# Kernel optimization log

Hardware: AMD Instinct MI355X
Metric: run time of the kernel (lower is better)

## Reference

```python
"""One inference step of a hybrid decoder trunk (RetNet retention || HGRN2 gated linear recurrence, gated merge, SwiGLU FFN).

Each layer:  h = RMSNorm(x);  one combined input projection h @ w_in whose columns are partitioned into
  retention q,k (RET_HEADS x RET_DK), v and swish gate (RET_HEADS x RET_DV),
  HGRN2 query, forget logits (HG_HEADS x HG_DK), input and output gate (HG_HEADS x HG_DV),
  two per-channel merge-gate logits (D_MODEL each).
  Retention (rotary q/k, per-head decay gamma_h = 1 - 2^(-5-h), chunkwise recurrent form) -> per-head RMSNorm -> swish gate -> w_ret_out (to D_MODEL).
  HGRN2 (f = lb + (1-lb) sigmoid(z), S_t = diag(f_t) S_{t-1} + (1-f_t) i_t^T, o_t = S_t^T q_t, chunkwise form) -> per-head RMSNorm -> swish gate -> w_hgrn_out (to D_MODEL).
  merged = sigmoid(g_a) * y_ret + sigmoid(g_b) * y_hgrn;  x = x + merged @ w_out
  x = x + SwiGLU(RMSNorm(x));  final RMSNorm after the trunk.

Inputs:
  x_prompt   (BATCH, SEQ, D_MODEL)          new sequences, positions 0..SEQ-1
  x_sample   (DEC_BATCH, DEC_SEQ, D_MODEL)  new tokens at positions PAST_LEN..PAST_LEN+DEC_SEQ-1
  state_ret  (DEPTH, DEC_BATCH, RET_HEADS, RET_DK, RET_DV)  retention state after PAST_LEN tokens
  state_hgrn (DEPTH, DEC_BATCH, HG_HEADS, HG_DK, HG_DV)     HGRN2 state after PAST_LEN tokens
  weights stacked along a leading DEPTH axis.
Outputs (tuple):
  y_prompt          (BATCH, SEQ, D_MODEL)
  y_sample          (DEC_BATCH, DEC_SEQ, D_MODEL)
  state_ret_prompt  (DEPTH, BATCH, RET_HEADS, RET_DK, RET_DV)
  state_hgrn_prompt (DEPTH, BATCH, HG_HEADS, HG_DK, HG_DV)
  state_ret_sample  (DEPTH, DEC_BATCH, RET_HEADS, RET_DK, RET_DV)
  state_hgrn_sample (DEPTH, DEC_BATCH, HG_HEADS, HG_DK, HG_DV)
"""
import math
import jax, jax.numpy as jnp
from jax import lax
import numpy as np

D_MODEL = 2048
BATCH = 4
SEQ = 2048
DEPTH = 1
DEC_BATCH = 128
DEC_SEQ = 1
PAST_LEN = 16384

RET_HEADS = 8
RET_DK = 128
RET_DV = 256
RET_QK = RET_HEADS * RET_DK
RET_V = RET_HEADS * RET_DV
RET_CHUNK = 128
ROPE_BASE = 10000.0
HG_HEADS = 8
HG_DK = 128
HG_DV = 128
HG_K = HG_HEADS * HG_DK
HG_V = HG_HEADS * HG_DV
HG_CHUNK = 16
D_FF = -(-8 * D_MODEL // (3 * 256)) * 256
EPS = 1e-6

IN_SIZES = [RET_QK, RET_QK, RET_V, RET_V, HG_K, HG_K, HG_V, HG_V, D_MODEL, D_MODEL]
IN_TOTAL = int(sum(IN_SIZES))
IN_OFFSETS = [int(o) for o in np.cumsum(IN_SIZES)[:-1]]


def rms_norm(x, g):
    xf = x.astype(jnp.float32)
    y = xf * lax.rsqrt(jnp.mean(xf * xf, axis=-1, keepdims=True) + EPS)
    return (y * g.astype(jnp.float32)).astype(x.dtype)


def head_rms(o):
    return o * lax.rsqrt(jnp.mean(o * o, axis=-1, keepdims=True) + EPS)


def to_heads(a, n_heads):
    B, T, _ = a.shape
    return a.reshape(B, T, n_heads, -1).transpose(0, 2, 1, 3).astype(jnp.float32)


def from_heads(a):
    B, H, T, d = a.shape
    return a.transpose(0, 2, 1, 3).reshape(B, T, H * d)


def rotary(x, pos):
    half = x.shape[-1] // 2
    inv_freq = ROPE_BASE ** (-jnp.arange(half, dtype=jnp.float32) / half)
    ang = pos.astype(jnp.float32)[:, None] * inv_freq[None, :]
    cos, sin = jnp.cos(ang), jnp.sin(ang)
    x1, x2 = x[..., :half], x[..., half:]
    return jnp.concatenate([x1 * cos - x2 * sin, x2 * cos + x1 * sin], axis=-1)


def split_chunks(a, n_chunks, c):
    B, H, T, d = a.shape
    return a.reshape(B, H, n_chunks, c, d).transpose(2, 0, 1, 3, 4)


def merge_chunks(a):
    N, B, H, C, d = a.shape
    return a.transpose(1, 2, 0, 3, 4).reshape(B, H, N * C, d)


def retention_chunkwise(q, k, v, s0, log_gamma):
    '''o_n = sum_{m<=n} gamma^(n-m) (q_n . k_m) v_m + carried state; q,k (B,H,T,dk), v (B,H,T,dv), s0 (B,H,dk,dv).'''
    B, H, T, _ = q.shape
    C = math.gcd(T, RET_CHUNK)
    N = T // C
    idx = jnp.arange(C, dtype=jnp.float32)
    diff = idx[:, None] - idx[None, :]
    lg = log_gamma[:, None, None]
    decay_mask = jnp.where(diff >= 0, jnp.exp(jnp.maximum(diff, 0.0) * lg), 0.0)
    q_decay = jnp.exp((idx + 1.0)[None, :] * log_gamma[:, None])[..., None]
    k_decay = jnp.exp((C - 1.0 - idx)[None, :] * log_gamma[:, None])[..., None]
    chunk_decay = jnp.exp(C * log_gamma)[:, None, None]

    def step(S, blk):
        qc, kc, vc = blk
        scores = jnp.einsum('bhnd,bhmd->bhnm', qc, kc) * decay_mask
        o = (jnp.einsum('bhnm,bhme->bhne', scores, vc)
             + jnp.einsum('bhnd,bhde->bhne', qc * q_decay, S))
        S = chunk_decay * S + jnp.einsum('bhmd,bhme->bhde', kc * k_decay, vc)
        return S, o

    S, o = lax.scan(step, s0, (split_chunks(q, N, C), split_chunks(k, N, C), split_chunks(v, N, C)))
    return merge_chunks(o), S


def hgrn2_chunkwise(q, k, logf, v, s0):
    '''S_t = diag(f_t) S_{t-1} + k_t^T v_t, o_t = S_t^T q_t; q,k,logf (B,H,T,dk), v (B,H,T,dv), s0 (B,H,dk,dv).'''
    B, H, T, _ = q.shape
    C = math.gcd(T, HG_CHUNK)
    N = T // C
    pos = jnp.arange(C)
    causal = (pos[:, None] >= pos[None, :])[:, :, None]

    def step(S, blk):
        qc, kc, lfc, vc = blk
        b = jnp.cumsum(lfc, axis=-2)
        rel = jnp.where(causal, b[:, :, :, None, :] - b[:, :, None, :, :], -jnp.inf)
        A = jnp.einsum('bhnd,bhmd,bhnmd->bhnm', qc, kc, jnp.exp(rel))
        o = (jnp.einsum('bhnm,bhme->bhne', A, vc)
             + jnp.einsum('bhnd,bhde->bhne', qc * jnp.exp(b), S))
        b_last = b[:, :, -1:, :]
        S = (jnp.exp(b_last[:, :, 0, :])[..., None] * S
             + jnp.einsum('bhmd,bhme->bhde', kc * jnp.exp(b_last - b), vc))
        return S, o

    blocks = (split_chunks(q, N, C), split_chunks(k, N, C), split_chunks(logf, N, C), split_chunks(v, N, C))
    S, o = lax.scan(step, s0, blocks)
    return merge_chunks(o), S


def decoder_layer(x, pos, s_ret, s_hg, lb, w_in, w_ret_out, w_hgrn_out, w_out,
                  norm_mix, norm_ffn, hgrn_norm, w_ffn_in, w_ffn_out):
    h = rms_norm(x, norm_mix)
    proj = h @ w_in
    rq, rk, rv, rg, hq, hf, hi, hg, ga, gb = jnp.split(proj, IN_OFFSETS, axis=-1)

    log_gamma = jnp.log(1.0 - 2.0 ** (-5.0 - jnp.arange(RET_HEADS, dtype=jnp.float32)))
    q = rotary(to_heads(rq, RET_HEADS), pos)
    k = rotary(to_heads(rk, RET_HEADS), pos) * (RET_DK ** -0.5)
    v = to_heads(rv, RET_HEADS)
    o_r, s_ret_new = retention_chunkwise(q, k, v, s_ret.astype(jnp.float32), log_gamma)
    o_r = from_heads(head_rms(o_r)) * jax.nn.silu(rg.astype(jnp.float32))
    y_a = o_r.astype(x.dtype) @ w_ret_out

    lbh = lb.reshape(HG_HEADS, 1, HG_DK)
    z = to_heads(hf, HG_HEADS)
    logf = jnp.logaddexp(jnp.log(lbh), jnp.log1p(-lbh) + jax.nn.log_sigmoid(z))
    k_in = (1.0 - lbh) * jax.nn.sigmoid(-z)
    qh = jax.nn.silu(to_heads(hq, HG_HEADS))
    o_h, s_hg_new = hgrn2_chunkwise(qh, k_in, logf, to_heads(hi, HG_HEADS), s_hg.astype(jnp.float32))
    o_h = head_rms(o_h) * hgrn_norm.astype(jnp.float32)
    o_h = from_heads(o_h) * jax.nn.silu(hg.astype(jnp.float32))
    y_b = o_h.astype(x.dtype) @ w_hgrn_out

    merged = jax.nn.sigmoid(ga) * y_a + jax.nn.sigmoid(gb) * y_b
    x = x + merged @ w_out

    h2 = rms_norm(x, norm_ffn)
    g, u = jnp.split(h2 @ w_ffn_in, [D_FF], axis=-1)
    x = x + (jax.nn.silu(g) * u) @ w_ffn_out
    return x, s_ret_new, s_hg_new


def setup_inputs(seed: int = 0) -> dict:
    key = jax.random.key(seed)
    ks = jax.random.split(key, 16)
    f32 = jnp.float32
    nrm = lambda k, shape, s: (jax.random.normal(k, shape, f32) * s)
    return {
        'x_prompt': nrm(ks[0], (BATCH, SEQ, D_MODEL), 1.0),
        'x_sample': nrm(ks[1], (DEC_BATCH, DEC_SEQ, D_MODEL), 1.0),
        'state_ret': nrm(ks[2], (DEPTH, DEC_BATCH, RET_HEADS, RET_DK, RET_DV), 0.5),
        'state_hgrn': nrm(ks[3], (DEPTH, DEC_BATCH, HG_HEADS, HG_DK, HG_DV), 0.5),
        'w_in': nrm(ks[4], (DEPTH, D_MODEL, IN_TOTAL), D_MODEL ** -0.5),
        'w_ret_out': nrm(ks[5], (DEPTH, RET_V, D_MODEL), RET_V ** -0.5),
        'w_hgrn_out': nrm(ks[6], (DEPTH, HG_V, D_MODEL), HG_V ** -0.5),
        'w_out': nrm(ks[7], (DEPTH, D_MODEL, D_MODEL), D_MODEL ** -0.5),
        'norm_mix': 1.0 + nrm(ks[8], (DEPTH, D_MODEL), 0.02),
        'norm_ffn': 1.0 + nrm(ks[9], (DEPTH, D_MODEL), 0.02),
        'hgrn_norm': 1.0 + nrm(ks[10], (DEPTH, HG_DV), 0.02),
        'hgrn_lb_logits': nrm(ks[11], (DEPTH + 1, HG_K), 0.5),
        'w_ffn_in': nrm(ks[12], (DEPTH, D_MODEL, 2 * D_FF), D_MODEL ** -0.5),
        'w_ffn_out': nrm(ks[13], (DEPTH, D_FF, D_MODEL), D_FF ** -0.5),
        'norm_final': 1.0 + nrm(ks[14], (D_MODEL,), 0.02),
    }


def reference(x_prompt, x_sample, state_ret, state_hgrn, w_in, w_ret_out, w_hgrn_out, w_out,
              norm_mix, norm_ffn, hgrn_norm, hgrn_lb_logits, w_ffn_in, w_ffn_out, norm_final):
    lower_bounds = jnp.cumsum(jax.nn.softmax(hgrn_lb_logits.astype(jnp.float32), axis=0), axis=0)

    pos_prompt = jnp.arange(x_prompt.shape[1])
    pos_sample = PAST_LEN + jnp.arange(x_sample.shape[1])
    b_prompt = x_prompt.shape[0]

    xp, xs = x_prompt, x_sample
    ret_p, hg_p, ret_s, hg_s = [], [], [], []
    for l in range(DEPTH):
        lw = (w_in[l], w_ret_out[l], w_hgrn_out[l], w_out[l], norm_mix[l], norm_ffn[l],
              hgrn_norm[l], w_ffn_in[l], w_ffn_out[l])
        zr = jnp.zeros((b_prompt, RET_HEADS, RET_DK, RET_DV), jnp.float32)
        zh = jnp.zeros((b_prompt, HG_HEADS, HG_DK, HG_DV), jnp.float32)
        xp, sr, sh = decoder_layer(xp, pos_prompt, zr, zh, lower_bounds[l], *lw)
        ret_p.append(sr.astype(state_ret.dtype))
        hg_p.append(sh.astype(state_hgrn.dtype))
        xs, sr, sh = decoder_layer(xs, pos_sample, state_ret[l], state_hgrn[l], lower_bounds[l], *lw)
        ret_s.append(sr.astype(state_ret.dtype))
        hg_s.append(sh.astype(state_hgrn.dtype))

    y_prompt = rms_norm(xp, norm_final)
    y_sample = rms_norm(xs, norm_final)
    return (y_prompt, y_sample, jnp.stack(ret_p), jnp.stack(hg_p), jnp.stack(ret_s), jnp.stack(hg_s))
```

## Files before the change

### kernel.hip

```cpp
#include <hip/hip_runtime.h>
#include <cstdio>
#include <cstdint>
constexpr int DMODEL = 2048, MROWS = 8320, MPAD = 8448, NIN = 14336, DFF = 5632, NWAVES = 8;
constexpr float EPS = 1e-6f;
constexpr size_t MiB = 1u << 20;
constexpr size_t WS_CTL = 0, CTL_ZERO_BYTES = 1 * MiB;
constexpr size_t WS_WRO = 1 * MiB, WS_WHO = 9 * MiB, WS_WOUT = 13 * MiB, WS_WFI = 21 * MiB, WS_WFO = 65 * MiB, WS_WIN = 87 * MiB;
constexpr size_t WS_XB = 143 * MiB;
constexpr size_t WS_Q = 176 * MiB, WS_K = WS_Q + 8448ull * 1024 * 2, WS_V = 209 * MiB, WS_RG = 242 * MiB, WS_HQ = 275 * MiB, WS_LOGF = WS_HQ + 8448ull * 1024 * 2;
constexpr size_t WS_HI = WS_LOGF + 8448ull * 1024 * 4, WS_HG = WS_HI + 8448ull * 1024 * 2, WS_GA = WS_HG + 8448ull * 1024 * 2, WS_GB = WS_GA + 8448ull * 2048 * 2;
constexpr size_t WS_KVLOC = WS_GB + 8448ull * 2048 * 2;
constexpr size_t WS_HSLOC = WS_KVLOC + 64 * MiB;
constexpr size_t WS_OH = WS_HSLOC + 32 * MiB;
constexpr size_t WS_MISC = WS_OH + 8448ull * 1024 * 2;
constexpr size_t WS_RR1 = WS_MISC, WS_COS = WS_RR1 + 64 * 1024, WS_SIN = WS_COS + 2049 * 64 * 4 + 256, WS_LB = WS_SIN + 2049 * 64 * 4 + 256, WS_BTOT = WS_LB + 4096, WS_END = WS_BTOT + 512 * 128 * 4;
constexpr size_t WS_OR = WS_XB;
constexpr size_t WS_SRT = WS_WIN, WS_SHT = WS_WIN + 32 * MiB;
constexpr size_t WS_YT = WS_KVLOC;
constexpr size_t WS_MG = WS_Q;
constexpr size_t WS_X1B = WS_V;
constexpr size_t WS_ACT = WS_RG;
static_assert(WS_GB + 8448ull * 2048 * 2 == WS_KVLOC && WS_K + 8448ull * 1024 * 2 == WS_V && WS_V + 8448ull * 2048 * 2 == WS_RG && WS_RG + 8448ull * 2048 * 2 == WS_HQ, "map");
static_assert(WS_YT + 8448ull * 2048 * 4 <= WS_OH && WS_ACT + 8448ull * 5632 * 2 <= WS_GA && WS_END <= 541 * MiB, "map2");
constexpr int CW_BAR = 4096;
// ... 444 lines not shown
#pragma unroll
        for (int dt = 0; dt < 8; ++dt) { const bf16x8 af = *(const LAS bf16x8*)&KT[(16 * dt + l15) * TP + 32 * ks + 8 * g];
            acc[dt][0] = MFMA16(af, b0, acc[dt][0]); acc[dt][1] = MFMA16(af, b1, acc[dt][1]); } }
    float* out = (float*)(ws + WS_KVLOC) + (size_t)item * 256 * 128;
#pragma unroll
    for (int dt = 0; dt < 8; ++dt)
#pragma unroll
        for (int et = 0; et < 2; ++et) *(f32x4*)(out + (32 * w + 16 * et + l15) * 128 + 16 * dt + 4 * g) = acc[dt][et];
}
__device__ __forceinline__ void p2_hg_item(Frame& F, int item) {
    unsigned char* ws = F.ws;
    const int sc = item & 15, h = (item >> 4) & 7, b = item >> 7, r0 = b * 2048 + sc * 128;
    const int w = F.wave, l15 = F.lane & 15, g = F.lane >> 4;
    LAS bf16* KT = (LAS bf16*)F.lds; LAS bf16* VT = KT + 128 * TP; LAS float* LQ = (LAS float*)(VT + 128 * TP);
    const float* Z = (const float*)(ws + WS_LOGF); const bf16* HI = (const bf16*)(ws + WS_HI); const float* LB = (const float*)(ws + WS_LB);
    __syncthreads();
    const int d = F.tid & 127, q = F.tid >> 7; const float oml = 1.0f - LB[h * 128 + d];
    float lf[32], kin[32]; float L = 0.f;
#pragma unroll
    for (int i = 0; i < 32; ++i) { const float z = Z[(size_t)(r0 + 32 * q + i) * 1024 + h * 128 + d]; kin[i] = oml / (1.0f + __expf(z)); lf[i] = log1pf(-kin[i]); L += lf[i]; }
    LQ[q * 128 + d] = L;
#pragma unroll
    for (int i = 0; i < 4; ++i) { const int u = F.tid + 512 * i, m = u & 127, e0 = (u >> 7) * 8;
        const v4u a = *(const v4u*)(HI + (size_t)(r0 + m) * 1024 + h * 128 + e0);
#pragma unroll
        for (int j = 0; j < 8; ++j) VT[(e0 + j) * TP + m] = (bf16)((a[j >> 1] >> (16 * (j & 1))) & 0xffffu); }
    __syncthreads();
    float run = 0.f;
#pragma unroll
    for (int q2 = 1; q2 < 4; ++q2) if (q2 > q) run += LQ[q2 * 128 + d];
#pragma unroll
    for (int blk = 3; blk >= 0; --blk) { float v[8];
#pragma unroll
        for (int jj = 7; jj >= 0; --jj) { const int i = 8 * blk + jj; v[jj] = kin[i] * __expf(run); run += lf[i]; }
        *(LAS bf16x8*)&KT[d * TP + 32 * q + 8 * blk] = pack_f8(v); }
    if (q == 0) ((float*)(ws + WS_BTOT))[item * 128 + d] = run;
    __syncthreads();
    f32x4 acc[8];
#pragma unroll
    for (int dt = 0; dt < 8; ++dt) acc[dt] = (f32x4){0.f, 0.f, 0.f, 0.f};
#pragma unroll
    for (int ks = 0; ks < 4; ++ks) { const bf16x8 b0 = *(const LAS bf16x8*)&VT[(16 * w + l15) * TP + 32 * ks + 8 * g];
#pragma unroll
        for (int dt = 0; dt < 8; ++dt) { const bf16x8 af = *(const LAS bf16x8*)&KT[(16 * dt + l15) * TP + 32 * ks + 8 * g]; acc[dt] = MFMA16(af, b0, acc[dt]); } }
    float* out = (float*)(ws + WS_HSLOC) + (size_t)item * 128 * 128;
#pragma unroll
    for (int dt = 0; dt < 8; ++dt) *(f32x4*)(out + (16 * w + l15) * 128 + 16 * dt + 4 * g) = acc[dt];
}
__device__ __forceinline__ void p2_sret_item(Frame& F, const Args& A, int it) {
    unsigned char* ws = F.ws; const int h = it & 7, b = it >> 3, r = 8192 + b;
    LAS float* qs = (LAS float*)F.lds; LAS float* ks = qs + 128; LAS float* vs = ks + 128; LAS float* ored = vs + 256;
    const bf16* Q = (const bf16*)(ws + WS_Q); const bf16* K = (const bf16*)(ws + WS_K); const bf16* V = (const bf16*)(ws + WS_V);
    __syncthreads();
    if (F.tid < 64) { const int d = F.tid; const float cs = ((const float*)(ws + WS_COS))[2048 * 64 + d], sn = ((const float*)(ws + WS_SIN))[2048 * 64 + d];
        const float q1 = bf2f(Q[(size_t)r * 1024 + h * 128 + d]), q2 = bf2f(Q[(size_t)r * 1024 + h * 128 + 64 + d]), k1 = bf2f(K[(size_t)r * 1024 + h * 128 + d]), k2 = bf2f(K[(size_t)r * 1024 + h * 128 + 64 + d]);
        qs[d] = q1 * cs - q2 * sn; qs[d + 64] = q2 * cs + q1 * sn; ks[d] = k1 * cs - k2 * sn; ks[d + 64] = k2 * cs + k1 * sn; }
    else if (F.tid >= 256) { const int e = F.tid - 256; vs[e] = bf2f(V[(size_t)r * 2048 + h * 256 + e]); }
    __syncthreads();
    const float gam = 1.0f - exp2f(-5.0f - (float)h);
    const int e4 = F.tid & 63, dq = F.tid >> 6;
    const float* Sin = A.in[2] + ((size_t)(b * 8 + h) * 128) * 256; float* Sout = F.out + OUT_SRS + ((size_t)(b * 8 + h) * 128) * 256;
    const f32x4 v4 = *(const LAS f32x4*)&vs[4 * e4]; f32x4 o = (f32x4){0.f, 0.f, 0.f, 0.f};
    f32x4 s[16];
#pragma unroll
    for (int i = 0; i < 16; ++i) s[i] = *(const f32x4*)(Sin + (size_t)(16 * dq + i) * 256 + 4 * e4);
#pragma unroll
    for (int i = 0; i < 16; ++i) { const int d = 16 * dq + i; s[i] = s[i] * gam + v4 * ks[d]; *(f32x4*)(Sout + (size_t)d * 256 + 4 * e4) = s[i]; o += s[i] * qs[d]; }
    *(LAS f32x4*)&ored[dq * 256 + 4 * e4] = o;
    __syncthreads();
    if (F.wave == 0) { float oo[4]; float ss = 0.f;
#pragma unroll
        for (int k = 0; k < 4; ++k) { const int e = F.lane + 64 * k; float t = 0.f;
#pragma unroll
            for (int j = 0; j < 8; ++j) t += ored[j * 256 + e];
            oo[k] = t; ss += t * t; }
        const float rr = 1.0f / sqrtf(wave_sum(ss) * (1.0f / 256.0f) + EPS);
        const bf16* RG = (const bf16*)(ws + WS_RG); bf16* OR = (bf16*)(ws + WS_OR);
#pragma unroll
        for (int k = 0; k < 4; ++k) { const size_t ix = (size_t)r * 2048 + h * 256 + F.lane + 64 * k; OR[ix] = (bf16)f2bf(oo[k] * rr * bf2f(RG[ix])); } }
}
__device__ __forceinline__ void p2_shg_item(Frame& F, const Args& A, int it) {
    unsigned char* ws = F.ws; const int h = it & 7, b = it >> 3, r = 8192 + b;
    LAS float* qs = (LAS float*)F.lds; LAS float* fs = qs + 128; LAS float* kn = fs + 128; LAS float* vs = kn + 128; LAS float* ored = vs + 128;
    __syncthreads();
    if (F.tid < 128) { const int d = F.tid; const size_t ix = (size_t)r * 1024 + h * 128 + d; const float z = ((const float*)(ws + WS_LOGF))[ix]; const float lb = ((const float*)(ws + WS_LB))[h * 128 + d];
        const float kin = (1.0f - lb) / (1.0f + __expf(z)); kn[d] = kin; fs[d] = 1.0f - kin; qs[d] = bf2f(((const bf16*)(ws + WS_HQ))[ix]); vs[d] = bf2f(((const bf16*)(ws + WS_HI))[ix]); }
    __syncthreads();
    const int e4 = F.tid & 31, dq = F.tid >> 5;
    const float* Sin = A.in[3] + ((size_t)(b * 8 + h) * 128) * 128; float* Sout = F.out + OUT_SHS + ((size_t)(b * 8 + h) * 128) * 128;
    const f32x4 v4 = *(const LAS f32x4*)&vs[4 * e4]; f32x4 o = (f32x4){0.f, 0.f, 0.f, 0.f};
    f32x4 s[8];
#pragma unroll
    for (int i = 0; i < 8; ++i) s[i] = *(const f32x4*)(Sin + (size_t)(8 * dq + i) * 128 + 4 * e4);
#pragma unroll
    for (int i = 0; i < 8; ++i) { const int d = 8 * dq + i; s[i] = s[i] * fs[d] + v4 * kn[d]; *(f32x4*)(Sout + (size_t)d * 128 + 4 * e4) = s[i]; o += s[i] * qs[d]; }
    *(LAS f32x4*)&ored[dq * 128 + 4 * e4] = o;
    __syncthreads();
    if (F.wave == 0) { float oo[2]; float ss = 0.f;
#pragma unroll
        for (int k = 0; k < 2; ++k) { const int e = F.lane + 64 * k; float t = 0.f;
#pragma unroll
            for (int j = 0; j < 16; ++j) t += ored[j * 128 + e];
            oo[k] = t; ss += t * t; }
        const float rr = 1.0f / sqrtf(wave_sum(ss) * (1.0f / 128.0f) + EPS);
        const bf16* HG = (const bf16*)(ws + WS_HG); bf16* OH = (bf16*)(ws + WS_OH);
#pragma unroll
        for (int k = 0; k < 2; ++k) { const int e = F.lane + 64 * k; const size_t ix = (size_t)r * 1024 + h * 128 + e; OH[ix] = (bf16)f2bf(oo[k] * rr * A.in[10][e] * bf2f(HG[ix])); } }
}
__device__ __forceinline__ void p2_phase(Frame& F, const Args& A) {
    for (int it = F.vcu; it < 512; it += F.G) p2_ret_item(F, it);
    for (int it = F.vcu; it < 512; it += F.G) p2_hg_item(F, it);
    for (int it = F.vcu; it < 1024; it += F.G) p2_sret_item(F, A, it);
    for (int it = F.vcu; it < 1024; it += F.G) p2_shg_item(F, A, it);
}
__device__ __forceinline__ void p3_phase(Frame& F) {
    unsigned char* ws = F.ws;
    const int gt = F.vcu * 512 + F.tid, NT = F.G * 512;
    for (int gid = gt; gid < 32 * 256 * 32; gid += NT) {
        const int bh = gid >> 13, e = (gid >> 5) & 255, d4 = gid & 31; const float cd = exp2f(128.0f * lg2gamma(bh & 7));
        const float* kv = (const float*)(ws + WS_KVLOC) + ((size_t)bh * 16 * 256 + e) * 128 + 4 * d4; bf16* st = (bf16*)(ws + WS_SRT) + ((size_t)bh * 16 * 256 + e) * 128 + 4 * d4;
        f32x4 x[16];
#pragma unroll
        for (int c = 0; c < 16; ++c) x[c] = *(const f32x4*)(kv + (size_t)c * 256 * 128);
        f32x4 S = (f32x4){0.f, 0.f, 0.f, 0.f};
#pragma unroll
        for (int c = 0; c < 16; ++c) { v2u p; p.x = pk2(S[0], S[1]); p.y = pk2(S[2], S[3]); *(v2u*)(st + (size_t)c * 256 * 128) = p; S = S * cd + x[c]; }
        float* fo = F.out + OUT_SRP + ((size_t)bh * 128 + 4 * d4) * 256 + e;
#pragma unroll
        for (int i = 0; i < 4; ++i) fo[(size_t)i * 256] = S[i];
    }
    for (int gid = gt; gid < 32 * 128 * 32; gid += NT) {
        const int bh = gid >> 12, e = (gid >> 5) & 127, d4 = gid & 31;
        const float* hs = (const float*)(ws + WS_HSLOC) + ((size_t)bh * 16 * 128 + e) * 128 + 4 * d4; bf16* st = (bf16*)(ws + WS_SHT) + ((size_t)bh * 16 * 128 + e) * 128 + 4 * d4;
        const float* bt = (const float*)(ws + WS_BTOT) + (size_t)bh * 16 * 128 + 4 * d4;
        f32x4 S = (f32x4){0.f, 0.f, 0.f, 0.f};
#pragma unroll 4
        for (int c = 0; c < 16; ++c) { const f32x4 x = *(const f32x4*)(hs + (size_t)c * 128 * 128); const f32x4 bb = *(const f32x4*)(bt + c * 128);
            v2u p; p.x = pk2(S[0], S[1]); p.y = pk2(S[2], S[3]); *(v2u*)(st + (size_t)c * 128 * 128) = p;
            S[0] = S[0] * __expf(bb[0]) + x[0]; S[1] = S[1] * __expf(bb[1]) + x[1]; S[2] = S[2] * __expf(bb[2]) + x[2]; S[3] = S[3] * __expf(bb[3]) + x[3]; }
        float* fo = F.out + OUT_SHP + ((size_t)bh * 128 + 4 * d4) * 128 + e;
#pragma unroll
        for (int i = 0; i < 4; ++i) fo[(size_t)i * 128] = S[i];
    }
}
__device__ __forceinline__ void p4_ret_item(Frame& F, int item) {
    unsigned char* ws = F.ws;
    const int c = item & 15, h = (item >> 4) & 7, b = item >> 7, r0 = b * 2048 + c * 128;
    const int w = F.wave, l15 = F.lane & 15, g = F.lane >> 4;
    LAS bf16* KS = (LAS bf16*)F.lds; LAS bf16* VT = KS + 128 * TP;
    const bf16* Qg = (const bf16*)(ws + WS_Q); const bf16* Kg = (const bf16*)(ws + WS_K); const bf16* Vg = (const bf16*)(ws + WS_V);
    const float* COS = (const float*)(ws + WS_COS); const float* SIN = (const float*)(ws + WS_SIN);
    const float lg = lg2gamma(h);
    __syncthreads();
#pragma unroll
    for (int i = 0; i < 2; ++i) { const int u = F.tid + 512 * i, d0 = (u & 7) * 8, m = u >> 3;
        const bf16* kp = Kg + (size_t)(r0 + m) * 1024 + h * 128 + d0; const v4u a = *(const v4u*)kp, bb = *(const v4u*)(kp + 64);
        const int pos = c * 128 + m; const f32x4 c0 = *(const f32x4*)(COS + pos * 64 + d0), c1 = *(const f32x4*)(COS + pos * 64 + d0 + 4), s0 = *(const f32x4*)(SIN + pos * 64 + d0), s1 = *(const f32x4*)(SIN + pos * 64 + d0 + 4);
        float o1[8], o2[8];
#pragma unroll
        for (int j = 0; j < 8; ++j) { const float x1 = bfe(a, j), x2 = bfe(bb, j), cj = j < 4 ? c0[j & 3] : c1[j & 3], sj = j < 4 ? s0[j & 3] : s1[j & 3]; o1[j] = x1 * cj - x2 * sj; o2[j] = x2 * cj + x1 * sj; }
        *(LAS bf16x8*)&KS[m * TP + d0] = pack_f8(o1); *(LAS bf16x8*)&KS[m * TP + 64 + d0] = pack_f8(o2); }
#pragma unroll
    for (int i = 0; i < 8; ++i) { const int u = F.tid + 512 * i, m = u & 127, e0 = (u >> 7) * 8;
        const v4u a = *(const v4u*)(Vg + (size_t)(r0 + m) * 2048 + h * 256 + e0);
#pragma unroll
        for (int j = 0; j < 8; ++j) VT[(e0 + j) * TP + m] = (bf16)((a[j >> 1] >> (16 * (j & 1))) & 0xffffu); }
    bf16x8 qf[4];
    { const int n = 16 * w + l15, pos = c * 128 + n; const bf16* qp = Qg + (size_t)(r0 + n) * 1024 + h * 128 + 8 * g;
      const v4u a0 = *(const v4u*)qp, a1 = *(const v4u*)(qp + 32), a2 = *(const v4u*)(qp + 64), a3 = *(const v4u*)(qp + 96);
      float r0v[8], r1v[8], r2v[8], r3v[8];
#pragma unroll
      for (int hlf = 0; hlf < 2; ++hlf) { const int dd = 32 * hlf + 8 * g;
          const f32x4 c0 = *(const f32x4*)(COS + pos * 64 + dd), c1 = *(const f32x4*)(COS + pos * 64 + dd + 4), s0 = *(const f32x4*)(SIN + pos * 64 + dd), s1 = *(const f32x4*)(SIN + pos * 64 + dd + 4);
#pragma unroll
          for (int j = 0; j < 8; ++j) { const float cj = j < 4 ? c0[j & 3] : c1[j & 3], sj = j < 4 ? s0[j & 3] : s1[j & 3];
              const float x1 = hlf == 0 ? bfe(a0, j) : bfe(a1, j), x2 = hlf == 0 ? bfe(a2, j) : bfe(a3, j);
              if (hlf == 0) { r0v[j] = x1 * cj - x2 * sj; r2v[j] = x2 * cj + x1 * sj; } else { r1v[j] = x1 * cj - x2 * sj; r3v[j] = x2 * cj + x1 * sj; } } }
      qf[0] = pack_f8(r0v); qf[1] = pack_f8(r1v); qf[2] = pack_f8(r2v); qf[3] = pack_f8(r3v); }
    __syncthreads();
    f32x4 O[16];
    { const bf16* st = (const bf16*)(ws + WS_SRT) + (size_t)item * 256 * 128 + 8 * g;
#pragma unroll
      for (int et = 0; et < 16; ++et) { f32x4 t = (f32x4){0.f, 0.f, 0.f, 0.f};
#pragma unroll
          for (int ks = 0; ks < 4; ++ks) { const bf16x8 sf = *(const bf16x8*)(st + (size_t)(16 * et + l15) * 128 + 32 * ks); t = MFMA16(qf[ks], sf, t); }
          O[et] = t; }
      float rs[4];
#pragma unroll
      for (int reg = 0; reg < 4; ++reg) rs[reg] = exp2f((float)(16 * w + 4 * g + reg + 1) * lg);
#pragma unroll
      for (int et = 0; et < 16; ++et)
#pragma unroll
          for (int reg = 0; reg < 4; ++reg) O[et][reg] *= rs[reg]; }
    bf16x8 pf[4];
#pragma unroll
    for (int s = 0; s < 4; ++s) { float pv[8];
#pragma unroll
        for (int hf = 0; hf < 2; ++hf) { const int mt = 2 * s + hf; f32x4 dd = (f32x4){0.f, 0.f, 0.f, 0.f};
            if (mt <= w) {
#pragma unroll
                for (int ks = 0; ks < 4; ++ks) { const bf16x8 kf = *(const LAS bf16x8*)&KS[(16 * mt + l15) * TP + 32 * ks + 8 * g]; dd = MFMA16(kf, qf[ks], dd); }
#pragma unroll
                for (int reg = 0; reg < 4; ++reg) { const int m = 16 * mt + 4 * g + reg, n = 16 * w + l15; dd[reg] = n >= m ? dd[reg] * exp2f((float)(n - m) * lg) : 0.f; } }
#pragma unroll
            for (int reg = 0; reg < 4; ++reg) pv[4 * hf + reg] = dd[reg]; }
        pf[s] = pack_f8(pv); }
#pragma unroll
    for (int s = 0; s < 4; ++s) if (2 * s <= w) {
#pragma unroll
        for (int et = 0; et < 16; ++et) { const LAS bf16* vp = &VT[(16 * et + l15) * TP + 32 * s + 4 * g];
            const bf16x4v lo = *(const LAS bf16x4v*)vp, hi = *(const LAS bf16x4v*)(vp + 16);
            const bf16x8 vf = __builtin_shufflevector(lo, hi, 0, 1, 2, 3, 4, 5, 6, 7); O[et] = MFMA16(pf[s], vf, O[et]); } }
    float ss[4] = {0.f, 0.f, 0.f, 0.f};
#pragma unroll
    for (int et = 0; et < 16; ++et)
#pragma unroll
        for (int reg = 0; reg < 4; ++reg) ss[reg] += O[et][reg] * O[et][reg];
#pragma unroll
    for (int reg = 0; reg < 4; ++reg) { float v = ss[reg]; v += __shfl_xor(v, 1); v += __shfl_xor(v, 2); v += __shfl_xor(v, 4); v += __shfl_xor(v, 8); ss[reg] = 1.0f / sqrtf(v * (1.0f / 256.0f) + EPS); }
    const bf16* RG = (const bf16*)(ws + WS_RG); bf16* OR = (bf16*)(ws + WS_OR);
#pragma unroll
    for (int reg = 0; reg < 4; ++reg) { const size_t rb = (size_t)(r0 + 16 * w + 4 * g + reg) * 2048 + h * 256 + l15;
#pragma unroll
        for (int et = 0; et < 16; ++et) OR[rb + 16 * et] = (bf16)f2bf(O[et][reg] * ss[reg] * bf2f(RG[rb + 16 * et])); }
}
__device__ __forceinline__ void p4_hg_item(Frame& F, const Args& A, int item) {
    unsigned char* ws = F.ws;
    const int sc = item & 15, h = (item >> 4) & 7, b = item >> 7, r0 = b * 2048 + sc * 128;
    const int w = F.wave, l15 = F.lane & 15, g = F.lane >> 4;
    LAS bf16* QP = (LAS bf16*)F.lds;
    LAS bf16* KP = QP + 64 * TP;
    LAS bf16* KU = KP + 64 * TP;
    LAS bf16* VT = KU + 128 * 72;
    LAS float* E15 = (LAS float*)(VT + 128 * 72);
    LAS float* OB = E15 + 4 * 128;
    const float* Z = (const float*)(ws + WS_LOGF); const bf16* HQ = (const bf16*)(ws + WS_HQ); const bf16* HI = (const bf16*)(ws + WS_HI); const float* LB = (const float*)(ws + WS_LB);
    f32x4 S[8];
    { const bf16* st = (const bf16*)(ws + WS_SHT) + (size_t)item * 128 * 128 + (size_t)(16 * w + l15) * 128 + 4 * g;
#pragma unroll
      for (int dt = 0; dt < 8; ++dt) { const v2u p = *(const v2u*)(st + 16 * dt); S[dt][0] = __uint_as_float(p.x << 16); S[dt][1] = __uint_as_float(p.x & 0xffff0000u); S[dt][2] = __uint_as_float(p.y << 16); S[dt][3] = __uint_as_float(p.y & 0xffff0000u); } }
    for (int hf = 0; hf < 2; ++hf) {
        const int rh = r0 + 64 * hf;
        __syncthreads();
        { const int d = F.tid & 127, sq = F.tid >> 7; const float oml = 1.0f - LB[h * 128 + d];
          float kin[16], bcum[16]; float bb = 0.f;
#pragma unroll
          for (int t = 0; t < 16; ++t) { const size_t ix = (size_t)(rh + 16 * sq + t) * 1024 + h * 128 + d; const float z = Z[ix]; const float q = bf2f(HQ[ix]);
              kin[t] = oml / (1.0f + __expf(z)); bb += log1pf(-kin[t]); bcum[t] = bb;
              QP[(16 * sq + t) * TP + d] = (bf16)f2bf(q * __expf(bb)); KP[(16 * sq + t) * TP + d] = (bf16)f2bf(kin[t] * __expf(fminf(-bb, 80.0f))); }
          E15[sq * 128 + d] = __expf(bb);
          float v[8];
#pragma unroll
          for (int t = 0; t < 8; ++t) v[t] = kin[t] * __expf(bb - bcum[t]);
          *(LAS bf16x8*)&KU[d * 72 + 16 * sq] = pack_f8(v);
#pragma unroll
          for (int t = 0; t < 8; ++t) v[t] = kin[8 + t] * __expf(bb - bcum[8 + t]);
          *(LAS bf16x8*)&KU[d * 72 + 16 * sq + 8] = pack_f8(v); }
#pragma unroll
        for (int i = 0; i < 2; ++i) { const int u = F.tid + 512 * i, m = u & 63, e0 = (u >> 6) * 8;
            const v4u a = *(const v4u*)(HI + (size_t)(rh + m) * 1024 + h * 128 + e0);
#pragma unroll
            for (int j = 0; j < 8; ++j) VT[(e0 + j) * 72 + m] = (bf16)((a[j >> 1] >> (16 * (j & 1))) & 0xffffu); }
        __syncthreads();
        const bf16x8 zero8 = (bf16x8){0, 0, 0, 0, 0, 0, 0, 0};
#pragma unroll
        for (int sq = 0; sq < 4; ++sq) {
            f32x4 at = (f32x4){0.f, 0.f, 0.f, 0.f};
#pragma unroll
            for (int ks = 0; ks < 4; ++ks) { const bf16x8 kf = *(const LAS bf16x8*)&KP[(16 * sq + l15) * TP + 32 * ks + 8 * g], qf = *(const LAS bf16x8*)&QP[(16 * sq + l15) * TP + 32 * ks + 8 * g]; at = MFMA16(kf, qf, at); }
            float pv[8];
#pragma unroll
            for (int reg = 0; reg < 4; ++reg) { pv[reg] = (4 * g + reg) <= l15 ? at[reg] : 0.f; pv[4 + reg] = 0.f; }
            const bf16x8 pfr = pack_f8(pv);
            f32x4 o;
            { const bf16x4v lo = *(const LAS bf16x4v*)&VT[(16 * w + l15) * 72 + 16 * sq + 4 * g]; const bf16x8 vf = __builtin_shufflevector(lo, (bf16x4v){0, 0, 0, 0}, 0, 1, 2, 3, 4, 5, 6, 7);
              const f32x4 z4 = {0.f, 0.f, 0.f, 0.f}; o = MFMA16(pfr, vf, z4); }
#pragma unroll
            for (int ks = 0; ks < 4; ++ks) { float sv[8];
#pragma unroll
                for (int jj = 0; jj < 8; ++jj) sv[jj] = S[2 * ks + (jj >> 2)][jj & 3];
                const bf16x8 sf = pack_f8(sv);
                const LAS bf16* qp = &QP[(16 * sq + l15) * TP + 32 * ks + 4 * g]; const bf16x4v lo = *(const LAS bf16x4v*)qp, hi = *(const LAS bf16x4v*)(qp + 16);
                const bf16x8 qf = __builtin_shufflevector(lo, hi, 0, 1, 2, 3, 4, 5, 6, 7); o = MFMA16(qf, sf, o); }
#pragma unroll
            for (int reg = 0; reg < 4; ++reg) OB[(16 * sq + 4 * g + reg) * 132 + 16 * w + l15] = o[reg];
            const bf16x8 vu = g < 2 ? *(const LAS bf16x8*)&VT[(16 * w + l15) * 72 + 16 * sq + 8 * g] : zero8;
#pragma unroll
            for (int dt = 0; dt < 8; ++dt) { const f32x4 ed = *(const LAS f32x4*)&E15[sq * 128 + 16 * dt + 4 * g];
                const bf16x8 kf = g < 2 ? *(const LAS bf16x8*)&KU[(16 * dt + l15) * 72 + 16 * sq + 8 * g] : zero8;
                S[dt] = MFMA16(kf, vu, S[dt] * ed); }
        }
        __syncthreads();
        { const bf16* HG = (const bf16*)(ws + WS_HG); bf16* OH = (bf16*)(ws + WS_OH);
#pragma unroll
          for (int i = 0; i < 8; ++i) { const int t = 8 * w + i; const float v0 = OB[t * 132 + F.lane], v1 = OB[t * 132 + 64 + F.lane];
              const float rr = 1.0f / sqrtf(wave_sum(v0 * v0 + v1 * v1) * (1.0f / 128.0f) + EPS); const size_t ix = (size_t)(rh + t) * 1024 + h * 128 + F.lane;
              OH[ix] = (bf16)f2bf(v0 * rr * A.in[10][F.lane] * bf2f(HG[ix])); OH[ix + 64] = (bf16)f2bf(v1 * rr * A.in[10][64 + F.lane] * bf2f(HG[ix + 64])); } }
    }
}
__device__ __forceinline__ void p4_phase(Frame& F, const Args& A) {
    for (int it = F.vcu; it < 512; it += F.G) p4_ret_item(F, it);
    for (int it = F.vcu; it < 512; it += F.G) p4_hg_item(F, A, it);
}
__global__ void __launch_bounds__(NWAVES * 64, 2) mk_fwd(Args args) {
    extern __shared__ __attribute__((aligned(16))) unsigned char lds[];
    Frame F;
    F.lds = (LAS unsigned char*)lds; F.MISC = (volatile LAS unsigned*)(F.lds + MISC_OFF);
    F.tid = threadIdx.x; F.lane = F.tid & 63; F.wave = __builtin_amdgcn_readfirstlane(F.tid >> 6);
    F.G = gridDim.x; { const int bx = blockIdx.x; F.vcu = (F.G % 8 == 0) ? (bx % 8) * (F.G / 8) + bx / 8 : bx; }
    F.ws = args.ws; F.out = args.out; F.ctl = (gu32*)(args.ws + WS_CTL);
    for (int u = F.tid; u < (LDS_BYTES - LDSCTL_OFF) / 4; u += NWAVES * 64) ((LAS unsigned*)(F.lds + LDSCTL_OFF))[u] = 0u;
    __syncthreads();
    XcdBarrier bar; bar.bar = (unsigned*)(F.ctl + CW_BAR); bar.x = 0; bar.st = nullptr;
    if (args.use_bar) bar = xcd_barrier_post((unsigned*)(F.ctl + CW_BAR), F.MISC + 8);
    const int lo = args.ph_lo, hi = args.ph_hi;
#define IN(k) (lo <= (k) && (k) < hi)
#define SEAM(k) do { if (IN(k) && IN((k) + 1)) xcd_barrier(bar); } while (0)
#ifndef PROBE_REPEAT
#define PROBE_REPEAT -1
#endif
#define NREP(k) ((PROBE_REPEAT == (k)) ? 2 : 1)
    unsigned char* ws = args.ws;
    if (PROBE_REPEAT == 0) { p0_prologue(F, args); xcd_barrier(bar); }
    if (IN(0)) { p0_prologue(F, args); } SEAM(0);
#define P1_BODY { \
        pg8::Gemm g{(const pg8::bf16_t*)(ws + WS_XB), (const pg8::bf16_t*)(ws + WS_WIN), MPAD, NIN, 2048}; pg8::StaticOrder S; S.init(MPAD, NIN, F.G, (int)blockIdx.x); \
        pg8::EpiInProj E{ws}; \
        pg8::gemm_phase<pg8::EpiInProj, pg8::StaticOrder, true, true>(F.lds, g, S, E); }
    if (PROBE_REPEAT == 1) { P1_BODY xcd_barrier(bar); }
    if (IN(1)) P1_BODY SEAM(1);
    if (PROBE_REPEAT == 2) { p2_phase(F, args); xcd_barrier(bar); }
    if (IN(2)) { p2_phase(F, args); } SEAM(2);
    if (PROBE_REPEAT == 3) { p3_phase(F); xcd_barrier(bar); }
    if (IN(3)) { p3_phase(F); } SEAM(3);
    if (PROBE_REPEAT == 4) { p4_phase(F, args); xcd_barrier(bar); }
    if (IN(4)) { p4_phase(F, args); } SEAM(4);
    if (IN(5)) {
        { pg8::Gemm g{(const pg8::bf16_t*)(ws + WS_OR), (const pg8::bf16_t*)(ws + WS_WRO), MPAD, 2048, 2048}; pg8::StaticOrder S; S.init(MPAD, 2048, F.G, (int)blockIdx.x);
          pg8::EpiGate<0> E{(const pg8::bf16_t*)(ws + WS_GA), (float*)(ws + WS_YT), (pg8::bf16_t*)(ws + WS_MG)};
          pg8::gemm_phase<pg8::EpiGate<0>, pg8::StaticOrder, true, true>(F.lds, g, S, E); }
        { pg8::Gemm g{(const pg8::bf16_t*)(ws + WS_OH), (const pg8::bf16_t*)(ws + WS_WHO), MPAD, 2048, 1024}; pg8::StaticOrder S; S.init(MPAD, 2048, F.G, (int)blockIdx.x);
          pg8::EpiGate<1> E{(const pg8::bf16_t*)(ws + WS_GB), (float*)(ws + WS_YT), (pg8::bf16_t*)(ws + WS_MG)};
          pg8::gemm_phase<pg8::EpiGate<1>, pg8::StaticOrder, true, true>(F.lds, g, S, E); }
    } SEAM(5);
    if (IN(6)) {
        pg8::Gemm g{(const pg8::bf16_t*)(ws + WS_MG), (const pg8::bf16_t*)(ws + WS_WOUT), MPAD, 2048, 2048}; pg8::StaticOrder S; S.init(MPAD, 2048, F.G, (int)blockIdx.x);
        pg8::EpiResid E{args.in[0], args.in[1], args.out, (pg8::bf16_t*)(ws + WS_X1B), (float*)(F.ctl + CW_SS1)};
        pg8::gemm_phase<pg8::EpiResid, pg8::StaticOrder, true, true>(F.lds, g, S, E);
    } SEAM(6);
    if (IN(7)) {
        pg8::Gemm g{(const pg8::bf16_t*)(ws + WS_X1B), (const pg8::bf16_t*)(ws + WS_WFI), MPAD, 2 * DFF, 2048}; pg8::StaticOrder S; S.init(MPAD, 2 * DFF, F.G, (int)blockIdx.x);
        pg8::EpiSwiglu E{(const float*)(F.ctl + CW_SS1), (pg8::bf16_t*)(ws + WS_ACT)};
        pg8::gemm_phase<pg8::EpiSwiglu, pg8::StaticOrder, true, true>(F.lds, g, S, E);
    } SEAM(7);
    if (IN(8)) {
        pg8::Gemm g{(const pg8::bf16_t*)(ws + WS_ACT), (const pg8::bf16_t*)(ws + WS_WFO), MPAD, 2048, DFF}; pg8::StaticOrder S; S.init(MPAD, 2048, F.G, (int)blockIdx.x);
        pg8::EpiResid E{args.out, args.out + OUT_YS, args.out, nullptr, (float*)(F.ctl + CW_SS2)};
        pg8::gemm_phase<pg8::EpiResid, pg8::StaticOrder, true, true>(F.lds, g, S, E);
    } SEAM(8);
    if (IN(9)) {
        const int gw = F.vcu * NWAVES + F.wave, NGW = F.G * NWAVES; const float* SS2 = (const float*)(F.ctl + CW_SS2);
        for (int m = gw; m < MROWS; m += NGW) { f32x4* xr = (f32x4*)(args.out + (size_t)m * 2048) + F.lane; const f32x4* gn = (const f32x4*)args.in[14] + F.lane;
            const float rr = 1.0f / sqrtf(SS2[m] * (1.0f / 2048.0f) + EPS);
#pragma unroll
            for (int j = 0; j < 8; ++j) xr[64 * j] = xr[64 * j] * rr * gn[64 * j]; }
    }
#undef IN
#undef SEAM
}
extern "C" void kernel_launch(void* const* d_in, const int* in_sizes, int n_in, void* d_out, int out_size, void* d_ws, size_t ws_size, hipStream_t stream) {
    static int grid = 0;
    if (grid == 0) {
        int dev = 0, cus = 0;
        if (ws_size < WS_END || n_in != 15) { fprintf(stderr, "kernel_launch: unexpected sizes (ws %zu, n_in %d)\n", ws_size, n_in); grid = -1; return; }
        if (hipGetDevice(&dev) != hipSuccess || hipDeviceGetAttribute(&cus, hipDeviceAttributeMultiprocessorCount, dev) != hipSuccess) { grid = -1; return; }
        if (hipFuncSetAttribute((const void*)mk_fwd, hipFuncAttributeMaxDynamicSharedMemorySize, LDS_BYTES) != hipSuccess) { fprintf(stderr, "kernel_launch: hipFuncSetAttribute failed\n"); grid = -1; return; }
        int per_cu = 0; (void)hipOccupancyMaxActiveBlocksPerMultiprocessor(&per_cu, (const void*)mk_fwd, NWAVES * 64, LDS_BYTES); (void)hipGetLastError();
        if (per_cu < 1) { fprintf(stderr, "kernel_launch: occupancy query says %d blocks per CU; nothing launched\n", per_cu); grid = -1; return; }
        grid = cus;
    }
    if (grid < 0) return;
    (void)hipMemsetAsync((char*)d_ws + WS_CTL, 0, CTL_ZERO_BYTES, stream);
    Args a{};
    for (int i = 0; i < 15; ++i) a.in[i] = (const float*)d_in[i];
    a.out = (float*)d_out; a.ws = (unsigned char*)d_ws; a.use_bar = 1; a.ph_lo = 0; a.ph_hi = 10;
    hipLaunchKernelGGL(mk_fwd, dim3(grid), dim3(NWAVES * 64), LDS_BYTES, stream, a);
}
```

Before: 1.771 ms.

## Split decode rows out of big GEMMs into dedicated skinny-M GEMM path

The main tiled GEMMs now cover only the 8192 prompt rows instead of the padded 8448. The 128 decode rows are handled by a new mini GEMM routine in which each wave owns a 16-column strip, streams K in 128-wide chunks through double-buffered LDS, and runs the same epilogues (in-projection, gated merge, residual plus sum of squares, SwiGLU). This removes the padded extra M tile from every large GEMM, at the cost of a serialized tail pass after each GEMM phase that may be poorly balanced across blocks.

```diff
diff --git a/kernel.hip b/kernel.hip
--- a/kernel.hip
+++ b/kernel.hip
@@ -770,6 +770,104 @@
     for (int it = F.vcu; it < 512; it += F.G) p4_ret_item(F, it);
     for (int it = F.vcu; it < 512; it += F.G) p4_hg_item(F, A, it);
 }
+namespace mini {
+using pg8::bf16_t; using pg8::u32x2; using pg8::silu4; using pg8::sigm4; using pg8::pack4; using pg8::unpack4;
+constexpr int AP = 136;
+template <bool TWO> __device__ __forceinline__ void core(Frame& F, const bf16_t* A, int lda, int K, const bf16_t* bp0, const bf16_t* bp1, f32x4 (&acc0)[8], f32x4 (&acc1)[8]) {
+    LAS bf16* AS = (LAS bf16*)F.lds; const int l15 = F.lane & 15, g = F.lane >> 4; const int nch = K >> 7; int cc = F.vcu % nch;
+    v4u pre[4]; bf16x8 b0[4], b1[4];
+    const int prow = F.tid >> 4, pc = (F.tid & 15) * 8;
+#pragma unroll
+    for (int i = 0; i < 4; ++i) pre[i] = *(const v4u*)(A + (size_t)(prow + 32 * i) * lda + cc * 128 + pc);
+    if (bp0) {
+#pragma unroll
+        for (int u = 0; u < 4; ++u) { b0[u] = *(const bf16x8*)(bp0 + cc * 128 + 32 * u); if (TWO) b1[u] = *(const bf16x8*)(bp1 + cc * 128 + 32 * u); } }
+    __syncthreads();
+    for (int c = 0; c < nch; ++c) {
+        LAS bf16* buf = AS + (c & 1) * (128 * AP);
+#pragma unroll
+        for (int i = 0; i < 4; ++i) *(LAS v4u*)&buf[(prow + 32 * i) * AP + pc] = pre[i];
+        bf16x8 c0[4], c1[4];
+#pragma unroll
+        for (int u = 0; u < 4; ++u) { c0[u] = b0[u]; if (TWO) c1[u] = b1[u]; }
+        cc = cc + 1 == nch ? 0 : cc + 1;
+        if (c + 1 < nch) {
+#pragma unroll
+            for (int i = 0; i < 4; ++i) pre[i] = *(const v4u*)(A + (size_t)(prow + 32 * i) * lda + cc * 128 + pc);
+            if (bp0) {
+#pragma unroll
+                for (int u = 0; u < 4; ++u) { b0[u] = *(const bf16x8*)(bp0 + cc * 128 + 32 * u); if (TWO) b1[u] = *(const bf16x8*)(bp1 + cc * 128 + 32 * u); } } }
+        __syncthreads();
+        if (bp0) {
+#pragma unroll
+            for (int u = 0; u < 4; ++u)
+#pragma unroll
+                for (int rt = 0; rt < 8; ++rt) { const bf16x8 a = *(const LAS bf16x8*)&buf[(16 * rt + l15) * AP + 32 * u + 8 * g];
+                    acc0[rt] = __builtin_amdgcn_mfma_f32_16x16x32_bf16(c0[u], a, acc0[rt], 0, 0, 0); if (TWO) acc1[rt] = __builtin_amdgcn_mfma_f32_16x16x32_bf16(c1[u], a, acc1[rt], 0, 0, 0); } }
+    }
+}
+#define MINI_ZERO(acc) _Pragma("unroll") for (int _i = 0; _i < 8; ++_i) acc[_i] = (f32x4){0.f, 0.f, 0.f, 0.f}
+__device__ __forceinline__ void inproj(Frame& F) {
+    unsigned char* ws = F.ws; const int l15 = F.lane & 15, g = F.lane >> 4;
+    if (F.vcu >= NIN / 16) return;
+    const int t = F.vcu + F.G * F.wave; const bool has = t < NIN / 16; const int n0 = 16 * t;
+    f32x4 acc[8]; MINI_ZERO(acc);
+    core<false>(F, (const bf16_t*)(ws + WS_XB) + 8192ull * 2048, 2048, 2048, has ? (const bf16_t*)(ws + WS_WIN) + (size_t)(n0 + l15) * 2048 + 8 * g : nullptr, nullptr, acc, acc);
+    if (!has) return;
+    const int c = n0 + 4 * g;
+    if (c >= 7168 && c < 8192) {
+#pragma unroll
+        for (int rt = 0; rt < 8; ++rt) *(f32x4*)((float*)(ws + WS_LOGF) + (size_t)(8192 + 16 * rt + l15) * 1024 + (c - 7168)) = acc[rt];
+        return; }
+    size_t od; int pitch, c0, act; float sc = 1.0f;
+    if (c < 1024) { od = WS_Q; pitch = 1024; c0 = 0; act = 0; } else if (c < 2048) { od = WS_K; pitch = 1024; c0 = 1024; act = 0; sc = 0.08838834764831845f; }
+    else if (c < 4096) { od = WS_V; pitch = 2048; c0 = 2048; act = 0; } else if (c < 6144) { od = WS_RG; pitch = 2048; c0 = 4096; act = 1; } else if (c < 7168) { od = WS_HQ; pitch = 1024; c0 = 6144; act = 1; }
+    else if (c < 9216) { od = WS_HI; pitch = 1024; c0 = 8192; act = 0; } else if (c < 10240) { od = WS_HG; pitch = 1024; c0 = 9216; act = 1; } else if (c < 12288) { od = WS_GA; pitch = 2048; c0 = 10240; act = 2; } else { od = WS_GB; pitch = 2048; c0 = 12288; act = 2; }
+#pragma unroll
+    for (int rt = 0; rt < 8; ++rt) { f32x4 v = acc[rt] * sc; if (act == 1) v = silu4(v); else if (act == 2) v = sigm4(v);
+        *(u32x2*)((bf16_t*)(ws + od) + (size_t)(8192 + 16 * rt + l15) * pitch + (c - c0)) = pack4(v); }
+}
+__device__ __forceinline__ void outproj(Frame& F) {
+    unsigned char* ws = F.ws; const int l15 = F.lane & 15, g = F.lane >> 4;
+    if (F.vcu >= 128) return;
+    const int t = F.vcu + F.G * F.wave; const bool has = t < 128; const int n0 = 16 * t;
+    f32x4 ya[8], yb[8]; MINI_ZERO(ya); MINI_ZERO(yb);
+    core<false>(F, (const bf16_t*)(ws + WS_OR) + 8192ull * 2048, 2048, 2048, has ? (const bf16_t*)(ws + WS_WRO) + (size_t)(n0 + l15) * 2048 + 8 * g : nullptr, nullptr, ya, ya);
+    core<false>(F, (const bf16_t*)(ws + WS_OH) + 8192ull * 1024, 1024, 1024, has ? (const bf16_t*)(ws + WS_WHO) + (size_t)(n0 + l15) * 1024 + 8 * g : nullptr, nullptr, yb, yb);
+    if (!has) return;
+#pragma unroll
+    for (int rt = 0; rt < 8; ++rt) { const size_t ix = (size_t)(8192 + 16 * rt + l15) * 2048 + n0 + 4 * g;
+        const f32x4 ga = unpack4(*(const u32x2*)((const bf16_t*)(ws + WS_GA) + ix)), gb = unpack4(*(const u32x2*)((const bf16_t*)(ws + WS_GB) + ix));
+        *(u32x2*)((bf16_t*)(ws + WS_MG) + ix) = pack4(ga * ya[rt] + gb * yb[rt]); }
+}
+__device__ __forceinline__ void resid(Frame& F, const bf16_t* Arows  , const bf16_t* Bt, int K, const float* XI  , float* XO  , bf16_t* XBo  , float* SS  ) {
+    const int l15 = F.lane & 15, g = F.lane >> 4;
+    if (F.vcu >= 128) return;
+    const int t = F.vcu + F.G * F.wave; const bool has = t < 128; const int n0 = 16 * t;
+    f32x4 acc[8]; MINI_ZERO(acc);
+    core<false>(F, Arows, K, K, has ? Bt + (size_t)(n0 + l15) * K + 8 * g : nullptr, nullptr, acc, acc);
+    if (!has) return;
+#pragma unroll
+    for (int rt = 0; rt < 8; ++rt) { const int rl = 16 * rt + l15; const size_t ix = (size_t)rl * 2048 + n0 + 4 * g;
+        f32x4 v = acc[rt] + *(const f32x4*)(XI + ix); *(f32x4*)(XO + ix) = v;
+        if (XBo) *(u32x2*)(XBo + ix) = pack4(v);
+        float ss = (v[0] * v[0] + v[1] * v[1]) + (v[2] * v[2] + v[3] * v[3]); ss += __shfl_xor(ss, 16); ss += __shfl_xor(ss, 32);
+        if (g == 0) atomicAdd(SS + rl, ss); }
+}
+__device__ __forceinline__ void swiglu(Frame& F) {
+    unsigned char* ws = F.ws; const int l15 = F.lane & 15, g = F.lane >> 4;
+    const int t = F.vcu + F.G * F.wave; const bool has = t < DFF / 16; const int ng = ((16 * t) >> 7) * 256 + ((16 * t) & 127);
+    f32x4 ag[8], au[8]; MINI_ZERO(ag); MINI_ZERO(au);
+    const bf16_t* A = (const bf16_t*)(ws + WS_X1B) + 8192ull * 2048;
+    const bf16_t* bg = has ? (const bf16_t*)(ws + WS_WFI) + (size_t)(ng + l15) * 2048 + 8 * g : nullptr;
+    core<true>(F, A, 2048, 2048, bg, has ? bg + 128 * 2048 : nullptr, ag, au);
+    if (!has) return;
+    const float* SS1 = (const float*)(F.ctl + CW_SS1);
+#pragma unroll
+    for (int rt = 0; rt < 8; ++rt) { const int r = 8192 + 16 * rt + l15; const float r2 = 1.0f / sqrtf(SS1[r] * (1.0f / 2048.0f) + EPS);
+        *(u32x2*)((bf16_t*)(ws + WS_ACT) + (size_t)r * DFF + 16 * t + 4 * g) = pack4(silu4(ag[rt] * r2) * (au[rt] * r2)); }
+}
+}
 __global__ void __launch_bounds__(NWAVES * 64, 2) mk_fwd(Args args) {
     extern __shared__ __attribute__((aligned(16))) unsigned char lds[];
     Frame F;
@@ -792,9 +890,9 @@
     if (PROBE_REPEAT == 0) { p0_prologue(F, args); xcd_barrier(bar); }
     if (IN(0)) { p0_prologue(F, args); } SEAM(0);
 #define P1_BODY { \
-        pg8::Gemm g{(const pg8::bf16_t*)(ws + WS_XB), (const pg8::bf16_t*)(ws + WS_WIN), MPAD, NIN, 2048}; pg8::StaticOrder S; S.init(MPAD, NIN, F.G, (int)blockIdx.x); \
+        pg8::Gemm g{(const pg8::bf16_t*)(ws + WS_XB), (const pg8::bf16_t*)(ws + WS_WIN), 8192, NIN, 2048}; pg8::StaticOrder S; S.init(8192, NIN, F.G, (int)blockIdx.x); \
         pg8::EpiInProj E{ws}; \
-        pg8::gemm_phase<pg8::EpiInProj, pg8::StaticOrder, true, true>(F.lds, g, S, E); }
+        pg8::gemm_phase<pg8::EpiInProj, pg8::StaticOrder, true, true>(F.lds, g, S, E); mini::inproj(F); }
     if (PROBE_REPEAT == 1) { P1_BODY xcd_barrier(bar); }
     if (IN(1)) P1_BODY SEAM(1);
     if (PROBE_REPEAT == 2) { p2_phase(F, args); xcd_barrier(bar); }
@@ -804,27 +902,31 @@
     if (PROBE_REPEAT == 4) { p4_phase(F, args); xcd_barrier(bar); }
     if (IN(4)) { p4_phase(F, args); } SEAM(4);
     if (IN(5)) {
-        { pg8::Gemm g{(const pg8::bf16_t*)(ws + WS_OR), (const pg8::bf16_t*)(ws + WS_WRO), MPAD, 2048, 2048}; pg8::StaticOrder S; S.init(MPAD, 2048, F.G, (int)blockIdx.x);
+        { pg8::Gemm g{(const pg8::bf16_t*)(ws + WS_OR), (const pg8::bf16_t*)(ws + WS_WRO), 8192, 2048, 2048}; pg8::StaticOrder S; S.init(8192, 2048, F.G, (int)blockIdx.x);
           pg8::EpiGate<0> E{(const pg8::bf16_t*)(ws + WS_GA), (float*)(ws + WS_YT), (pg8::bf16_t*)(ws + WS_MG)};
           pg8::gemm_phase<pg8::EpiGate<0>, pg8::StaticOrder, true, true>(F.lds, g, S, E); }
-        { pg8::Gemm g{(const pg8::bf16_t*)(ws + WS_OH), (const pg8::bf16_t*)(ws + WS_WHO), MPAD, 2048, 1024}; pg8::StaticOrder S; S.init(MPAD, 2048, F.G, (int)blockIdx.x);
+        { pg8::Gemm g{(const pg8::bf16_t*)(ws + WS_OH), (const pg8::bf16_t*)(ws + WS_WHO), 8192, 2048, 1024}; pg8::StaticOrder S; S.init(8192, 2048, F.G, (int)blockIdx.x);
           pg8::EpiGate<1> E{(const pg8::bf16_t*)(ws + WS_GB), (float*)(ws + WS_YT), (pg8::bf16_t*)(ws + WS_MG)};
           pg8::gemm_phase<pg8::EpiGate<1>, pg8::StaticOrder, true, true>(F.lds, g, S, E); }
+        mini::outproj(F);
     } SEAM(5);
     if (IN(6)) {
-        pg8::Gemm g{(const pg8::bf16_t*)(ws + WS_MG), (const pg8::bf16_t*)(ws + WS_WOUT), MPAD, 2048, 2048}; pg8::StaticOrder S; S.init(MPAD, 2048, F.G, (int)blockIdx.x);
+        pg8::Gemm g{(const pg8::bf16_t*)(ws + WS_MG), (const pg8::bf16_t*)(ws + WS_WOUT), 8192, 2048, 2048}; pg8::StaticOrder S; S.init(8192, 2048, F.G, (int)blockIdx.x);
         pg8::EpiResid E{args.in[0], args.in[1], args.out, (pg8::bf16_t*)(ws + WS_X1B), (float*)(F.ctl + CW_SS1)};
         pg8::gemm_phase<pg8::EpiResid, pg8::StaticOrder, true, true>(F.lds, g, S, E);
+        mini::resid(F, (const pg8::bf16_t*)(ws + WS_MG) + 8192ull * 2048, (const pg8::bf16_t*)(ws + WS_WOUT), 2048, args.in[1], args.out + OUT_YS, (pg8::bf16_t*)(ws + WS_X1B) + 8192ull * 2048, (float*)(F.ctl + CW_SS1) + 8192);
     } SEAM(6);
     if (IN(7)) {
-        pg8::Gemm g{(const pg8::bf16_t*)(ws + WS_X1B), (const pg8::bf16_t*)(ws + WS_WFI), MPAD, 2 * DFF, 2048}; pg8::StaticOrder S; S.init(MPAD, 2 * DFF, F.G, (int)blockIdx.x);
+        pg8::Gemm g{(const pg8::bf16_t*)(ws + WS_X1B), (const pg8::bf16_t*)(ws + WS_WFI), 8192, 2 * DFF, 2048}; pg8::StaticOrder S; S.init(8192, 2 * DFF, F.G, (int)blockIdx.x);
         pg8::EpiSwiglu E{(const float*)(F.ctl + CW_SS1), (pg8::bf16_t*)(ws + WS_ACT)};
         pg8::gemm_phase<pg8::EpiSwiglu, pg8::StaticOrder, true, true>(F.lds, g, S, E);
+        mini::swiglu(F);
     } SEAM(7);
     if (IN(8)) {
-        pg8::Gemm g{(const pg8::bf16_t*)(ws + WS_ACT), (const pg8::bf16_t*)(ws + WS_WFO), MPAD, 2048, DFF}; pg8::StaticOrder S; S.init(MPAD, 2048, F.G, (int)blockIdx.x);
+        pg8::Gemm g{(const pg8::bf16_t*)(ws + WS_ACT), (const pg8::bf16_t*)(ws + WS_WFO), 8192, 2048, DFF}; pg8::StaticOrder S; S.init(8192, 2048, F.G, (int)blockIdx.x);
         pg8::EpiResid E{args.out, args.out + OUT_YS, args.out, nullptr, (float*)(F.ctl + CW_SS2)};
         pg8::gemm_phase<pg8::EpiResid, pg8::StaticOrder, true, true>(F.lds, g, S, E);
+        mini::resid(F, (const pg8::bf16_t*)(ws + WS_ACT) + 8192ull * DFF, (const pg8::bf16_t*)(ws + WS_WFO), DFF, args.out + OUT_YS, args.out + OUT_YS, nullptr, (float*)(F.ctl + CW_SS2) + 8192);
     } SEAM(8);
     if (IN(9)) {
         const int gw = F.vcu * NWAVES + F.wave, NGW = F.G * NWAVES; const float* SS2 = (const float*)(F.ctl + CW_SS2);
```

New measurement: 1.657 ms. -6.4%, faster.
